# Kernel optimization log

Hardware: AMD Instinct MI355X
Metric: run time of the kernel (lower is better)

Reference implementation:

```python
import jax, jax.numpy as jnp
from jax import lax
import numpy as np

D_MODEL = 1024
BATCH = 2
SEQ = 8192
DEPTH = 1
DEC_BATCH = 128
DEC_SEQ = 8
PAST_LEN = 2048
PAGE_SIZE = 128

H_FOX = 8
DH_FOX = 64
FOX_BLOCK = 128
FOX_BIAS_CENTER = 2.0
H_GLA = 4
DK_GLA = 64
DV_GLA = 128
GLA_GATE_RANK = 16
GLA_TAU = 16.0
GLA_CHUNK = 64
N_MEM = 256
H_MEM = 4
DH_MEM = D_MODEL // H_MEM
N_KEYS = 128
N_EXPERTS = N_KEYS * N_KEYS
H_PEER = 8
D_KEY = 256
PEER_TOPK = 16
PEER_BLOCK = 256

EPS = 1e-6
NEG_INF = -1e30
FOX_W = H_FOX * DH_FOX
GLA_KW = H_GLA * DK_GLA
GLA_VW = H_GLA * DV_GLA
MIX_W = FOX_W + GLA_VW
IN_SIZES = (FOX_W, FOX_W, FOX_W, H_FOX, GLA_KW, GLA_KW, GLA_VW, GLA_GATE_RANK, GLA_VW)
D_IN = sum(IN_SIZES)


def rmsnorm(x, g):
    xf = x.astype(jnp.float32)
    y = xf * lax.rsqrt(jnp.mean(xf * xf, axis=-1, keepdims=True) + EPS)
    return (y * g.astype(jnp.float32)).astype(x.dtype)


def mixer_inputs(h, w_in, b_fox_f, w_gla_gate2, b_gla_gate):
    B, L, _ = h.shape
    splits = [int(s) for s in np.cumsum(IN_SIZES)[:-1]]
    fq, fk, fv, ff, gq, gk, gv, gg, gr = jnp.split(h @ w_in, splits, axis=-1)
    fq = fq.reshape(B, L, H_FOX, DH_FOX)
    fk = fk.reshape(B, L, H_FOX, DH_FOX)
    fv = fv.reshape(B, L, H_FOX, DH_FOX)
    logf = jax.nn.log_sigmoid((ff + b_fox_f).astype(jnp.float32))
    gq = gq.reshape(B, L, H_GLA, DK_GLA) * (DK_GLA ** -0.5)
    gk = gk.reshape(B, L, H_GLA, DK_GLA)
    gv = gv.reshape(B, L, H_GLA, DV_GLA)
    z = (gg @ w_gla_gate2 + b_gla_gate).astype(jnp.float32)
    log_a = (jax.nn.log_sigmoid(z) / GLA_TAU).reshape(B, L, H_GLA, DK_GLA)
    return fq, fk, fv, logf, gq, gk, gv, log_a, gr


def fox_prompt(q, k, v, logf):
    B, L, H, Dh = q.shape
    scale = Dh ** -0.5
    c_t = jnp.cumsum(logf, axis=1).transpose(0, 2, 1)
    nb = L // FOX_BLOCK
    qb = q.reshape(B, nb, FOX_BLOCK, H, Dh).transpose(1, 0, 2, 3, 4)
    cb = c_t.reshape(B, H, nb, FOX_BLOCK).transpose(2, 0, 1, 3)
    starts = jnp.arange(nb, dtype=jnp.int32) * FOX_BLOCK
    k_pos = jnp.arange(L, dtype=jnp.int32)

    def block(args):
        qi, ci, s0 = args
        s = jnp.einsum('bqhd,bkhd->bhqk', qi, k).astype(jnp.float32) * scale
        s = s + ci[..., :, None] - c_t[:, :, None, :]
        q_pos = s0 + jnp.arange(FOX_BLOCK, dtype=jnp.int32)
        s = jnp.where(k_pos[None, :] <= q_pos[:, None], s, NEG_INF)
        p = jax.nn.softmax(s, axis=-1).astype(v.dtype)
        return jnp.einsum('bhqk,bkhd->bqhd', p, v)

    o = lax.map(block, (qb, cb, starts))
    return o.transpose(1, 0, 2, 3, 4).reshape(B, L, H * Dh)


def fox_sample(q, k, v, logf, k_past, v_past, logf_past):
    B, L, H, Dh = q.shape
    P = k_past.shape[1]
    scale = Dh ** -0.5
    c_past = jnp.cumsum(logf_past.astype(jnp.float32), axis=1).transpose(0, 2, 1)
    c_new = c_past[:, :, -1:] + jnp.cumsum(logf, axis=1).transpose(0, 2, 1)
    s_past = jnp.einsum('bqhd,bkhd->bhqk', q, k_past).astype(jnp.float32) * scale
    s_past = s_past + c_new[..., :, None] - c_past[:, :, None, :]
    s_new = jnp.einsum('bqhd,bkhd->bhqk', q, k).astype(jnp.float32) * scale
    s_new = s_new + c_new[..., :, None] - c_new[:, :, None, :]
    s_new = jnp.where(jnp.tril(jnp.ones((L, L), dtype=bool)), s_new, NEG_INF)
    p = jax.nn.softmax(jnp.concatenate([s_past, s_new], axis=-1), axis=-1).astype(v.dtype)
    o = jnp.einsum('bhqk,bkhd->bqhd', p[..., :P], v_past) + jnp.einsum('bhqk,bkhd->bqhd', p[..., P:], v)
    return o.reshape(B, L, H * Dh)


def gla_chunk_size(L):
    return GLA_CHUNK if L % GLA_CHUNK == 0 else L


def gla_chunked(q, k, v, log_a, s0, chunk):
    B, L, H, dk = q.shape
    dv = v.shape[-1]
    n = L // chunk

    def blk(t):
        return t.astype(jnp.float32).reshape(B, n, chunk, H, t.shape[-1]).transpose(0, 3, 1, 2, 4)

    q, k, v, la = blk(q), blk(k), blk(v), blk(log_a)
    b = jnp.cumsum(la, axis=3)
    b_last = b[:, :, :, -1:, :]
    q_dec = q * jnp.exp(b)
    att = jnp.einsum('bhncd,bhnsd->bhncs', q_dec, k * jnp.exp(-b))
    att = jnp.where(jnp.tril(jnp.ones((chunk, chunk), dtype=bool)), att, 0.0)
    o_intra = jnp.einsum('bhncs,bhnse->bhnce', att, v)
    chunk_kv = jnp.einsum('bhnsd,bhnse->nbhde', k * jnp.exp(b_last - b), v)
    decay = jnp.exp(b_last[:, :, :, 0, :]).transpose(2, 0, 1, 3)

    def step(S, inp):
        dec, kv = inp
        return dec[..., None] * S + kv, S

    s_final, s_prev = lax.scan(step, s0.astype(jnp.float32), (decay, chunk_kv))
    o_inter = jnp.einsum('bhncd,nbhde->bhnce', q_dec, s_prev)
    o = (o_intra + o_inter).transpose(0, 2, 3, 1, 4).reshape(B, L, H, dv)
    return o, s_final


def mix_out(fox_o, gla_o, gr, g_gla_out, w_out):
    B, L = fox_o.shape[:2]
    gla_n = rmsnorm(gla_o, g_gla_out.reshape(H_GLA, DV_GLA)).reshape(B, L, GLA_VW)
    gla_n = gla_n * jax.nn.silu(gr.astype(jnp.float32))
    merged = jnp.concatenate([fox_o, gla_n.astype(fox_o.dtype)], axis=-1)
    return merged @ w_out


def memory_kv(mem, g_mem, w_mem_k, w_mem_v):
    B, M, _ = mem.shape
    m = rmsnorm(mem, g_mem)
    return (m @ w_mem_k).reshape(B, M, H_MEM, DH_MEM), (m @ w_mem_v).reshape(B, M, H_MEM, DH_MEM)


def cross_attn(h, mk, mv, w_q, w_o):
    B, L, _ = h.shape
    q = (h @ w_q).reshape(B, L, H_MEM, DH_MEM)
    s = jnp.einsum('blhd,bmhd->bhlm', q, mk).astype(jnp.float32) * (DH_MEM ** -0.5)
    p = jax.nn.softmax(s, axis=-1).astype(mv.dtype)
    o = jnp.einsum('bhlm,bmhd->blhd', p, mv).reshape(B, L, H_MEM * DH_MEM)
    return o @ w_o


def peer_ffn(h, w_q, subkeys, u, v):
    shp = h.shape
    hf = h.reshape(-1, shp[-1])
    T = hf.shape[0]
    pad = (-T) % PEER_BLOCK
    hp = jnp.pad(hf, ((0, pad), (0, 0))).reshape(-1, PEER_BLOCK, shp[-1])

    def block(hb):
        q = (hb @ w_q).reshape(PEER_BLOCK, H_PEER, 2, D_KEY // 2)
        s1 = jnp.einsum('thd,kd->thk', q[:, :, 0], subkeys[0]).astype(jnp.float32)
        s2 = jnp.einsum('thd,kd->thk', q[:, :, 1], subkeys[1]).astype(jnp.float32)
        v1, i1 = lax.top_k(s1, PEER_TOPK)
        v2, i2 = lax.top_k(s2, PEER_TOPK)
        cand = (v1[..., :, None] + v2[..., None, :]).reshape(PEER_BLOCK, H_PEER, PEER_TOPK * PEER_TOPK)
        sc, ci = lax.top_k(cand, PEER_TOPK)
        e = (jnp.take_along_axis(i1, ci // PEER_TOPK, axis=-1) * N_KEYS
             + jnp.take_along_axis(i2, ci % PEER_TOPK, axis=-1))
        g = jax.nn.softmax(sc, axis=-1)
        a = jax.nn.gelu(jnp.einsum('thkd,td->thk', u[e], hb).astype(jnp.float32))
        w = (g * a).astype(hb.dtype)
        return jnp.einsum('thk,thkd->td', w, v[e])

    out = lax.map(block, hp).reshape(-1, shp[-1])[:T]
    return out.reshape(shp)


def setup_inputs(seed: int = 0) -> dict:
    key = jax.random.key(seed)
    ks = iter(jax.random.split(key, 32))

    def nrm(shape, scale):
        return jax.random.normal(next(ks), shape, jnp.float32) * scale

    def gain(shape):
        return 1.0 + nrm(shape, 0.02)

    n_pages = PAST_LEN // PAGE_SIZE
    n_pool = (DEC_BATCH * n_pages * 5) // 4
    x_prompt = nrm((BATCH, SEQ, D_MODEL), 1.0)
    x_sample = nrm((DEC_BATCH, DEC_SEQ, D_MODEL), 1.0)
    cache_fox_k = nrm((DEPTH, n_pool, PAGE_SIZE, H_FOX, DH_FOX), 1.0)
    cache_fox_v = nrm((DEPTH, n_pool, PAGE_SIZE, H_FOX, DH_FOX), 1.0)
    cache_fox_logf = jax.nn.log_sigmoid(FOX_BIAS_CENTER + nrm((DEPTH, n_pool, PAGE_SIZE, H_FOX), 1.0))
    state_gla = nrm((DEPTH, DEC_BATCH, H_GLA, DK_GLA, DV_GLA), 1.0)
    cache_mem_k = nrm((DEPTH, DEC_BATCH, N_MEM, H_MEM, DH_MEM), 1.0)
    cache_mem_v = nrm((DEPTH, DEC_BATCH, N_MEM, H_MEM, DH_MEM), 1.0)
    page_table = jax.random.permutation(next(ks), n_pool)[:DEC_BATCH * n_pages]
    page_table = page_table.reshape(DEC_BATCH, n_pages).astype(jnp.int32)
    mem_prompt = nrm((BATCH, N_MEM, D_MODEL), 1.0)
    return {
        'x_prompt': x_prompt,
        'x_sample': x_sample,
        'cache_fox_k': cache_fox_k,
        'cache_fox_v': cache_fox_v,
        'cache_fox_logf': cache_fox_logf,
        'state_gla': state_gla,
        'cache_mem_k': cache_mem_k,
        'cache_mem_v': cache_mem_v,
        'page_table': page_table,
        'mem_prompt': mem_prompt,
        'g_mix': gain((DEPTH, D_MODEL)),
        'w_in': nrm((DEPTH, D_MODEL, D_IN), D_MODEL ** -0.5),
        'b_fox_f': FOX_BIAS_CENTER + nrm((DEPTH, H_FOX), 0.1),
        'w_gla_gate2': nrm((DEPTH, GLA_GATE_RANK, GLA_KW), GLA_GATE_RANK ** -0.5),
        'b_gla_gate': nrm((DEPTH, GLA_KW), 0.1),
        'g_gla_out': gain((DEPTH, GLA_VW)),
        'w_out': nrm((DEPTH, MIX_W, D_MODEL), MIX_W ** -0.5),
        'g_cross': gain((DEPTH, D_MODEL)),
        'g_mem': gain((DEPTH, D_MODEL)),
        'w_mem_k': nrm((DEPTH, D_MODEL, H_MEM * DH_MEM), D_MODEL ** -0.5),
        'w_mem_v': nrm((DEPTH, D_MODEL, H_MEM * DH_MEM), D_MODEL ** -0.5),
        'w_cross_q': nrm((DEPTH, D_MODEL, H_MEM * DH_MEM), D_MODEL ** -0.5),
        'w_cross_o': nrm((DEPTH, H_MEM * DH_MEM, D_MODEL), D_MODEL ** -0.5),
        'g_ffn': gain((DEPTH, D_MODEL)),
        'peer_w_q': nrm((DEPTH, D_MODEL, H_PEER * D_KEY), D_MODEL ** -0.5),
        'peer_subkeys': nrm((DEPTH, 2, N_KEYS, D_KEY // 2), (D_KEY // 2) ** -0.5),
        'peer_u': nrm((DEPTH, N_EXPERTS, D_MODEL), D_MODEL ** -0.5),
        'peer_v': nrm((DEPTH, N_EXPERTS, D_MODEL), D_MODEL ** -0.5),
        'g_final': gain((D_MODEL,)),
    }


def reference(x_prompt, x_sample, cache_fox_k, cache_fox_v, cache_fox_logf, state_gla,
              cache_mem_k, cache_mem_v, page_table, mem_prompt, g_mix, w_in, b_fox_f,
              w_gla_gate2, b_gla_gate, g_gla_out, w_out, g_cross, g_mem, w_mem_k, w_mem_v,
              w_cross_q, w_cross_o, g_ffn, peer_w_q, peer_subkeys, peer_u, peer_v, g_final):
    xp, xs = x_prompt, x_sample
    Bp, Lp = xp.shape[:2]
    Bs, Ls = xs.shape[:2]
    fk_p, fv_p, fl_p, gs_p, mk_p, mv_p = [], [], [], [], [], []
    fk_s, fv_s, fl_s, gs_s = [], [], [], []
# ... rest of the reference not shown
```

## Files before the change

kernel.hip:

```cpp
#define PH_MAX 13
#include <hip/hip_runtime.h>
#include <cstdio>
#include <cstdint>

namespace pg8 {
#define PG8_LAS __attribute__((address_space(3)))
typedef unsigned short bf16_t;
typedef short bf16x8 __attribute__((ext_vector_type(8)));
typedef float f32x4 __attribute__((ext_vector_type(4)));
typedef unsigned u32x4 __attribute__((ext_vector_type(4)));
typedef unsigned u32x2 __attribute__((ext_vector_type(2)));
constexpr int BM = 256, BK = 64, HALF = 128, HTB = HALF * BK * 2  , STAGE_BYTES = 8 * HTB, NXCD = 8, WGM = 8;

__host__ __device__ __forceinline__ int lds_byte(int r, int c) { const int st = (r >> 4) * 2 + (c >> 5), rr = r & 15, cc = c & 31, ob = rr * 64 + cc * 2; return st * 1024 + (ob ^ (((ob >> 9) & 1) << 5)); }
__host__ __device__ __forceinline__ void stage_rc(int b, int& R, int& C) { const int st = b / 1024, sb = b % 1024, swz = sb ^ (((sb >> 9) & 1) << 5); R = (st >> 1) * 16 + swz / 64; C = (st & 1) * 32 + (swz % 64) / 2; }

struct Unit { int pm, pn; };
struct Gemm { const bf16_t* A; const bf16_t* Bt; int lda, ldb, K; };

struct StaticOrder {
    int nM, nN, nwg, G, c;
    __host__ __device__ void init(int M, int N, int G_, int c_) { nM = M / BM; nN = N / BM; nwg = nM * nN; G = G_; c = c_; }
    __host__ __device__ bool next(int i, Unit& u) const {
        const long L = (long)i * G + c; if (L >= nwg) return false;
// ... 100 lines not shown
}
}

#define GAS __attribute__((address_space(1)))
#define LAS __attribute__((address_space(3)))
typedef unsigned short bf16;
typedef unsigned v4u __attribute__((ext_vector_type(4)));
typedef unsigned v2u __attribute__((ext_vector_type(2)));
typedef float f32x4 __attribute__((ext_vector_type(4)));
typedef float f32x2 __attribute__((ext_vector_type(2)));
typedef float f32x16 __attribute__((ext_vector_type(16)));
typedef short bf16x8 __attribute__((ext_vector_type(8)));
typedef short s16x4 __attribute__((ext_vector_type(4)));
typedef GAS unsigned gu32;
#define RLX_AGENT __ATOMIC_RELAXED, __HIP_MEMORY_SCOPE_AGENT
#define LDS_WAIT() asm volatile("s_waitcnt lgkmcnt(0)" ::: "memory")
#define VM_WAIT() asm volatile("s_waitcnt vmcnt(0)" ::: "memory")
__device__ __forceinline__ unsigned f2bf(float f) { unsigned u = __builtin_bit_cast(unsigned, f); return (u + 0x7fffu + ((u >> 16) & 1u)) >> 16; }
__device__ __forceinline__ unsigned pk2(float lo, float hi) { return f2bf(lo) | (f2bf(hi) << 16); }
__device__ __forceinline__ float bf2f(unsigned short b) { return __builtin_bit_cast(float, (unsigned)b << 16); }
__device__ __forceinline__ float bflo(unsigned u) { return __builtin_bit_cast(float, u << 16); }
__device__ __forceinline__ float bfhi(unsigned u) { return __builtin_bit_cast(float, u & 0xffff0000u); }


__device__ __forceinline__ int lane_id() { int r; asm volatile("v_mbcnt_lo_u32_b32 %0, -1, 0\n\tv_mbcnt_hi_u32_b32 %0, -1, %0" : "=v"(r)); return r; }
#define TID_IS_ZERO(wave_) ((wave_) == 0 && lane_id() == 0)
#define XB_TMO      128
#define XB_XCNT(j)  (256  + 64 * (j))
#define XB_XSUB(j)  (1280 + 64 * (j))
#define XB_XGEN(j)  (2304 + 64 * (j))
#define XB_TOP      3328
#define XB_TOPGEN   3392
#define XCD_BAR_WORDS 3456
#define XB_SPIN_CAP (1u << 18)

__device__ __forceinline__ unsigned xb_ld(unsigned* p)              { return __hip_atomic_load(p, __ATOMIC_RELAXED, __HIP_MEMORY_SCOPE_AGENT); }
__device__ __forceinline__ unsigned xb_add(unsigned* p, unsigned v) { return __hip_atomic_fetch_add(p, v, __ATOMIC_RELAXED, __HIP_MEMORY_SCOPE_AGENT); }
__device__ __forceinline__ unsigned xb_xcc_id() { return (unsigned)__builtin_amdgcn_s_getreg((3 << 11) | 20) & 0xFu; }
#define XB_SPIN(cond, bar) do { unsigned _sp = 0; while (cond) { __builtin_amdgcn_s_sleep(1); \
    if ((++_sp & 255u) == 0u) { if (xb_ld(&(bar)[XB_TMO])) break; if (_sp > XB_SPIN_CAP) { atomicAdd(&(bar)[XB_TMO], 1u); break; } } } } while (0)

struct XcdBarrier {
    unsigned* bar; unsigned x; int wave;
    volatile LAS unsigned* st;
};

// ... 179 lines not shown
#pragma unroll
                    for (int n = 0; n < 2; ++n) { const int col = col0 + bj * 128 + n * 16; f32x4 v = acc[ai][bj][m][n];
                        if (rsq) { v[0] *= rs; v[1] *= rs; v[2] *= rs; v[3] *= rs; }
                        if (r0) v += *(const f32x4*)(rp + col);
                        if (d32) *(f32x4*)(d32 + (size_t)row * ld32 + col) = v;
                        if (ssq) ss += (v[0] * v[0] + v[1] * v[1]) + (v[2] * v[2] + v[3] * v[3]);
                        if (d16) { f32x4 w = v; if (gcol) w = w * *(const f32x4*)(gcol + col);
                            v2u o; o.x = pg8::cvt_pk_bf16(w[0] * sc16, w[1] * sc16); o.y = pg8::cvt_pk_bf16(w[2] * sc16, w[3] * sc16); *(v2u*)(d16 + (size_t)row * ld16 + col) = o; } }
                if (ssq) { ss += __shfl_xor(ss, 16); ss += __shfl_xor(ss, 32); if (fq == 0) atomicAdd(ssq + row, ss); } }
    }
};
struct EpiInProj {
    static constexpr bool PERM = false, AFTER_DRAIN = false;
    float* out; unsigned char* ws; const float* bff;
    __device__ __forceinline__ void operator()(const f32x4 (&acc)[2][2][4][2], const Unit& u, int wr, int wc, int fr, int fq) const {
        const int pn = u.pn; const bool smp = u.pm >= 64;
        int row0 = u.pm * 256 + wr * 64 + fr;
        int orow0 = (smp ? (u.pm - 64) * 256 : u.pm * 256) + wr * 64 + fr;
        asm volatile("" : "+v"(row0), "+v"(orow0));
        float* d32 = nullptr; int ld32 = 0; bool d32_grp = false; bf16* d16 = nullptr; int ld16 = 0; float s32 = 1.f, s16 = 1.f; int cb = 0;
        if (pn < 2) { d16 = (bf16*)(ws + WS_QF); ld16 = 512; s16 = C2F; cb = pn * 256; }
        else if (pn < 4) { d32 = out + (smp ? O_FKS : O_FKP); ld32 = 512; d32_grp = true; d16 = (bf16*)(ws + WS_KF); ld16 = 512; cb = (pn - 2) * 256; }
        else if (pn < 6) { d32 = out + (smp ? O_FVS : O_FVP); ld32 = 512; d32_grp = true; d16 = (bf16*)(ws + WS_VF); ld16 = 512; cb = (pn - 4) * 256; }
        else if (pn == 6) { d32 = (float*)(ws + WS_GQ); ld32 = 256; s32 = 0.125f; }
        else if (pn == 7) { d32 = (float*)(ws + WS_GK); ld32 = 256; }
        else if (pn < 10) { d32 = (float*)(ws + WS_GV); ld32 = 512; cb = (pn - 8) * 256; }
        else if (pn < 12) { d32 = (float*)(ws + WS_GR); ld32 = 512; cb = (pn - 10) * 256; }
        if (pn < 12) {
#pragma unroll
            for (int ai = 0; ai < 2; ++ai)
#pragma unroll
                for (int m = 0; m < 4; ++m) { const int row = row0 + ai * 128 + m * 16, orow = orow0 + ai * 128 + m * 16;
#pragma unroll
                    for (int bj = 0; bj < 2; ++bj)
#pragma unroll
                        for (int n = 0; n < 2; ++n) { const int col = cb + wc * 32 + fq * 4 + bj * 128 + n * 16; const f32x4 v = acc[ai][bj][m][n];
                            if (d32) *(f32x4*)(d32 + (size_t)(d32_grp ? orow : row) * ld32 + col) = v * s32;
                            if (d16) { v2u o; o.x = pg8::cvt_pk_bf16(v[0] * s16, v[1] * s16); o.y = pg8::cvt_pk_bf16(v[2] * s16, v[3] * s16); *(v2u*)(d16 + (size_t)row * ld16 + col) = o; } } }
        } else {
            if (wc == 0) {
                float* lf = out + (smp ? O_LFS : O_LFP); float* ggp = (float*)(ws + WS_GG);
#pragma unroll
                for (int ai = 0; ai < 2; ++ai)
#pragma unroll
                    for (int m = 0; m < 4; ++m) { const int row = row0 + ai * 128 + m * 16, orow = orow0 + ai * 128 + m * 16;
#pragma unroll
                        for (int n = 0; n < 2; ++n) { const int col = n * 16 + fq * 4; const f32x4 v = acc[ai][0][m][n];
                            if (col < 8) { f32x4 o; const f32x4 b = *(const f32x4*)(bff + col);
                                o[0] = log_sigmoid(v[0] + b[0]); o[1] = log_sigmoid(v[1] + b[1]); o[2] = log_sigmoid(v[2] + b[2]); o[3] = log_sigmoid(v[3] + b[3]);
                                *(f32x4*)(lf + (size_t)orow * 8 + col) = o; }
// ... 153 lines not shown
    for (int e = F.tid; e < nt * 16; e += NTHR) GGS[e] = gg[(size_t)row0 * 16 + e];
    const int dk = F.tid & 63; float wc[16];
#pragma unroll
    for (int r = 0; r < 16; ++r) wc[r] = w2[r * 256 + h * 64 + dk];
    const float bb = bg[h * 64 + dk];
    __syncthreads();
    for (int t = F.tid >> 6; t < nt; t += 8) { float z = bb;
#pragma unroll
        for (int q = 0; q < 4; ++q) { const f32x4 g4 = *(const LAS f32x4*)(GGS + t * 16 + 4 * q); z += g4.x * wc[4 * q] + g4.y * wc[4 * q + 1] + g4.z * wc[4 * q + 2] + g4.w * wc[4 * q + 3]; }
        LA[t * 64 + dk] = log_sigmoid(z) * (1.f / 16.f); }
}
__device__ __forceinline__ void gla_cumsum64(const Frame& F, LAS float* LA, LAS float* SEG) {
    const int dk = F.lane, w = F.wave; float v[8]; float run = 0.f;
#pragma unroll
    for (int i = 0; i < 8; ++i) { run += LA[(8 * w + i) * 64 + dk]; v[i] = run; }
    SEG[w * 64 + dk] = run;
    __syncthreads();
    float pre = 0.f;
    for (int j = 0; j < w; ++j) pre += SEG[j * 64 + dk];
#pragma unroll
    for (int i = 0; i < 8; ++i) LA[(8 * w + i) * 64 + dk] = v[i] + pre;
    __syncthreads();
}
__device__ __forceinline__ void gla_g1_unit(const Frame& F, const Args& a, int u) {
    unsigned char* ws = a.ws;
    const int b = u >> 9, h = (u >> 7) & 3, n = u & 127; const int row0 = b * SEQ + n * 64;
    LAS float* LA = (LAS float*)F.lds; LAS float* KR = LA + 4096; LAS float* SEG = KR + 4096; LAS float* GGS = SEG + 512; LAS float* VS = GGS + 1024;
#pragma unroll
    for (int i = 0; i < 16; ++i) { const int e = F.tid + NTHR * i; VS[e] = ((const float*)(ws + WS_GV))[(size_t)(row0 + (e >> 7)) * 512 + h * 128 + (e & 127)]; }
    float gkv[8];
#pragma unroll
    for (int i = 0; i < 8; ++i) { const int e = F.tid + NTHR * i; gkv[i] = ((const float*)(ws + WS_GK))[(size_t)(row0 + (e >> 6)) * 256 + h * 64 + (e & 63)]; }
    gla_gate_tile(F, (const float*)(ws + WS_GG), (const float*)a.in[I_WG2], (const float*)a.in[I_BG], row0, h, 64, LA, GGS);
    __syncthreads();
    gla_cumsum64(F, LA, SEG);
    if (F.tid < 64) ((float*)(ws + WS_GDEC))[(size_t)((b * 4 + h) * 128 + n) * 64 + F.tid] = __expf(LA[63 * 64 + F.tid]);
    float* bbuf = (float*)(ws + WS_BB);
#pragma unroll
    for (int i = 0; i < 8; ++i) { const int e = F.tid + NTHR * i; const int t = e >> 6, dk = e & 63; const float bb = LA[e]; bbuf[(size_t)(row0 + t) * 256 + h * 64 + dk] = bb;
        KR[e] = gkv[i] * __expf(LA[63 * 64 + dk] - bb); }
    __syncthreads();
    {
        const int dvq = F.tid & 31, dkq = F.tid >> 5; float acc[4][4];
#pragma unroll
        for (int i = 0; i < 4; ++i)
#pragma unroll
            for (int j = 0; j < 4; ++j) acc[i][j] = 0.f;
#pragma unroll 8
        for (int t = 0; t < 64; ++t) { const f32x4 v4 = *(const LAS f32x4*)(VS + t * 128 + 4 * dvq), k4 = *(const LAS f32x4*)(KR + t * 64 + 4 * dkq);
#pragma unroll
            for (int i = 0; i < 4; ++i)
#pragma unroll
                for (int j = 0; j < 4; ++j) acc[i][j] += k4[i] * v4[j]; }
        float* kv = (float*)(ws + WS_GKV) + ((size_t)((b * 4 + h) * 128 + n) * 64 + 4 * dkq) * 128 + 4 * dvq;
#pragma unroll
        for (int i = 0; i < 4; ++i) *(f32x4*)(kv + (size_t)i * 128) = (f32x4){acc[i][0], acc[i][1], acc[i][2], acc[i][3]};
    }
    __syncthreads();
}
__device__ __forceinline__ void gla_scan(const Frame& F, const Args& a) {
    int tid = F.wave * 64 + lane_id(); asm volatile("" : "+v"(tid));
    if (tid >= 256) return;
    for (int e = F.vcu * 256 + tid; e < 65536; e += F.G * 256) {
    const int bh = e >> 13, dk = (e >> 7) & 63, dv = e & 127;
    float* kv = (float*)(a.ws + WS_GKV) + ((size_t)bh * 128 * 64 + dk) * 128 + dv; const float* dc = (const float*)(a.ws + WS_GDEC) + (size_t)bh * 128 * 64 + dk;
    float S = 0.f;
    for (int n0 = 0; n0 < 128; n0 += 8) { float kvv[8], dd[8];
#pragma unroll
        for (int j = 0; j < 8; ++j) { kvv[j] = kv[(size_t)(n0 + j) * 8192]; dd[j] = dc[(size_t)(n0 + j) * 64]; }
#pragma unroll
        for (int j = 0; j < 8; ++j) { kv[(size_t)(n0 + j) * 8192] = S; S = dd[j] * S + kvv[j]; } }
    a.out[O_GSP + (size_t)bh * 8192 + dk * 128 + dv] = S;
    }
}
__device__ __forceinline__ float silu(float x) { return x / (1.f + __expf(-x)); }
__device__ __forceinline__ void gla_sample_unit(const Frame& F, const Args& a, int u) {
    unsigned char* ws = a.ws;
    const int bs = u >> 2, h = u & 3; const int row0 = TP + bs * LS;
    LAS float* LA = (LAS float*)F.lds; LAS float* BL = LA + 512; LAS float* QD = BL + 64; LAS float* KI = QD + 512; LAS float* KR = KI + 512; LAS float* ATT = KR + 512; LAS float* OP = ATT + 64; LAS float* VS = OP + 4096;
    gla_gate_tile(F, (const float*)(ws + WS_GG), (const float*)a.in[I_WG2], (const float*)a.in[I_BG], row0, h, 8, LA, VS + 1024);
#pragma unroll
    for (int i = 0; i < 2; ++i) { const int e = F.tid + NTHR * i; VS[e] = ((const float*)(ws + WS_GV))[(size_t)(row0 + (e >> 7)) * 512 + h * 128 + (e & 127)]; }
    __syncthreads();
    if (F.tid < 64) { float run = 0.f;
#pragma unroll
        for (int t = 0; t < 8; ++t) { run += LA[t * 64 + F.tid]; LA[t * 64 + F.tid] = run; } BL[F.tid] = run; }
    __syncthreads();
    { const int e = F.tid, t = e >> 6, dk = e & 63; const float bb = LA[e];
      const float q = ((const float*)(ws + WS_GQ))[(size_t)(row0 + t) * 256 + h * 64 + dk], k = ((const float*)(ws + WS_GK))[(size_t)(row0 + t) * 256 + h * 64 + dk];
      QD[e] = q * __expf(bb); KI[e] = k * __expf(-bb); KR[e] = k * __expf(BL[dk] - bb); }
    __syncthreads();
    if (F.tid < 64) { const int t = F.tid >> 3, s = F.tid & 7; float acc = 0.f;
        if (s <= t) { for (int dk = 0; dk < 64; ++dk) acc += QD[t * 64 + dk] * KI[s * 64 + dk]; }
        ATT[F.tid] = acc; }
    const int dv = F.tid & 127, dkg = F.tid >> 7;
    {
        const float* st = (const float*)a.in[I_SGLA] + ((size_t)(bs * 4 + h) * 64 + dkg * 16) * 128 + dv;
        float S0[16];
#pragma unroll
        for (int i = 0; i < 16; ++i) S0[i] = st[(size_t)i * 128];
#pragma unroll
        for (int t = 0; t < 8; ++t) { float o = 0.f;
#pragma unroll
            for (int i = 0; i < 16; ++i) o += QD[t * 64 + dkg * 16 + i] * S0[i];
            OP[(dkg * 8 + t) * 128 + dv] = o; }
        float* so = a.out + O_GSS + ((size_t)(bs * 4 + h) * 64 + dkg * 16) * 128 + dv;
#pragma unroll
        for (int i = 0; i < 16; ++i) { float sn = __expf(BL[dkg * 16 + i]) * S0[i];
#pragma unroll
            for (int t = 0; t < 8; ++t) sn += KR[t * 64 + dkg * 16 + i] * VS[t * 128 + dv];
            so[(size_t)i * 128] = sn; }
    }
    __syncthreads();
    {
        const int t = F.wave; float o[2]; float ss = 0.f;
#pragma unroll
        for (int j = 0; j < 2; ++j) { const int d = 2 * F.lane + j; float v = OP[(0 * 8 + t) * 128 + d] + OP[(1 * 8 + t) * 128 + d] + OP[(2 * 8 + t) * 128 + d] + OP[(3 * 8 + t) * 128 + d];
            for (int s = 0; s <= t; ++s) v += ATT[t * 8 + s] * VS[s * 128 + d];
            o[j] = v; ss += v * v; }
        const float r = rsqrtf(wave_sum(ss) * (1.f / 128.f) + EPS);
        const float* ggo = (const float*)a.in[I_GGO] + h * 128 + 2 * F.lane; const float* gr = (const float*)(ws + WS_GR) + (size_t)(row0 + t) * 512 + h * 128 + 2 * F.lane;
        const float y0 = o[0] * r * ggo[0] * silu(gr[0]), y1 = o[1] * r * ggo[1] * silu(gr[1]);
        *(unsigned*)((bf16*)(ws + WS_MERGED) + (size_t)(row0 + t) * DM + 512 + h * 128 + 2 * F.lane) = pk2(y0, y1);
    }
    __syncthreads();
}


typedef short v4i16_t __attribute__((ext_vector_type(4)));
__device__ __forceinline__ s16x4 lds_tr16(LAS unsigned char* p) { return __builtin_bit_cast(s16x4, __builtin_amdgcn_ds_read_tr16_b64_v4i16((LAS v4i16_t*)p)); }
__device__ __forceinline__ int crow(int r, int hi) { return (r & 3) + 8 * (r >> 2) + 4 * hi; }
__device__ __forceinline__ float fexp2(float x) { return __builtin_amdgcn_exp2f(x); }
constexpr float FOX_SKIP = 160.f;


__device__ __forceinline__ void fox_norms_item(const Frame& F, const bf16* QF, const bf16* KF, const float* logf, float* FN, float* LC, float* BT, int item) {
    const int bh = item >> 5, qb = item & 31, b = bh >> 3, h = bh & 7;
    float qm = 0.f, km = 0.f;
    const float* lp = logf + ((size_t)b * SEQ + qb * 256 + 4 * F.lane) * 8 + h;
    const float l0 = lp[0], l1 = lp[8], l2 = lp[16], l3 = lp[24];
#pragma unroll
    for (int i = 0; i < 4; ++i) { const size_t row = (size_t)b * SEQ + qb * 256 + i * 64 + F.lane;
        const v4u* qp = (const v4u*)(QF + row * 512 + h * 64); const v4u* kp = (const v4u*)(KF + row * 512 + h * 64); float qs = 0.f, ks = 0.f;
#pragma unroll
        for (int c = 0; c < 8; ++c) { const v4u q = qp[c], k = kp[c];
#pragma unroll
            for (int j = 0; j < 4; ++j) { qs += bflo(q[j]) * bflo(q[j]) + bfhi(q[j]) * bfhi(q[j]); ks += bflo(k[j]) * bflo(k[j]) + bfhi(k[j]) * bfhi(k[j]); } }
        qm = fmaxf(qm, qs); km = fmaxf(km, ks); }
#pragma unroll
    for (int o = 1; o < 64; o <<= 1) { qm = fmaxf(qm, __shfl_xor(qm, o)); km = fmaxf(km, __shfl_xor(km, o)); }
    const float c0 = l0, c1 = c0 + l1, c2 = c1 + l2, c3 = c2 + l3; float v = c3;
#pragma unroll
    for (int o = 1; o < 64; o <<= 1) { const float t = __shfl_up(v, o); if (F.lane >= o) v += t; }
    const float ex = v - c3;
// ... 344 lines not shown
    dec_park<64>(w, CB + F.wave * WSTR, ln);
    __syncthreads();
    dec_combine<64>(F.wave * 64 + ln, CB, (bf16*)(ws + WS_MERGED) + (size_t)(TP + bs * LS) * DM + h * 64, DM);
    __syncthreads();
}
__device__ __forceinline__ void cross_sample_unit(const Frame& F, const Args& a, int u) {
    unsigned char* ws = a.ws; const int bs = u >> 2, h = u & 3;
    LAS float* PL = (LAS float*)F.lds + F.wave * DEC_PL; LAS float* CB = (LAS float*)F.lds + 8 * DEC_PL; constexpr int WSTR = 16 + 8 * 256;
    bf16x8 qa[8]; dec_load_q<256>(qa, (const bf16*)(ws + WS_QC) + (size_t)(TP + bs * LS) * DM + h * 256, DM, F.lane);
    DecW<256> w; dec_init(w);
    const float* Kb = (const float*)a.in[I_CMK] + ((size_t)(bs * 256 + F.wave * 32) * 4 + h) * 256; const float* Vb = (const float*)a.in[I_CMV] + ((size_t)(bs * 256 + F.wave * 32) * 4 + h) * 256;
#pragma unroll 1
    for (int c = 0; c < 2; ++c) dec_chunk<256, 1, 0>(w, qa, Kb + (size_t)c * 16 * 1024, Vb + (size_t)c * 16 * 1024, 1024, nullptr, 0.f, PL, F.lane);
    dec_park<256>(w, CB + F.wave * WSTR, F.lane);
    __syncthreads();
    dec_combine<256>(F.tid, CB, (bf16*)(ws + WS_OC) + (size_t)(TP + bs * LS) * DM + h * 256, DM);
    __syncthreads();
}


__device__ __forceinline__ void gla_g3_unit(const Frame& F, const Args& a, int u) {
    unsigned char* ws = a.ws;
    const int b = u >> 9, h = (u >> 7) & 3, n = u & 127; const int row0 = b * SEQ + n * 64;
    LAS float* QDT = (LAS float*)F.lds; LAS float* KIT = QDT + 4352; LAS float* LA = KIT + 4352; LAS float* ATT = LA; LAS float* VS = LA + 4352; LAS float* SP = VS + 8192;
#pragma unroll
    for (int i = 0; i < 16; ++i) { const int e = F.tid + NTHR * i; VS[e] = ((const float*)(ws + WS_GV))[(size_t)(row0 + (e >> 7)) * 512 + h * 128 + (e & 127)];
        SP[e] = ((const float*)(ws + WS_GKV))[((size_t)((b * 4 + h) * 128 + n) * 64) * 128 + e]; }
#pragma unroll
    for (int i = 0; i < 8; ++i) { const int e = F.tid + NTHR * i, t = e >> 6, dk = e & 63; const size_t gi = (size_t)(row0 + t) * 256 + h * 64 + dk;
        const float bb = ((const float*)(ws + WS_BB))[gi];
        QDT[dk * 68 + t] = ((const float*)(ws + WS_GQ))[gi] * __expf(bb); KIT[dk * 68 + t] = ((const float*)(ws + WS_GK))[gi] * __expf(-bb); }
    __syncthreads();
    {
        const int tp = F.tid & 31, sq = F.tid >> 5; float acc[2][4];
#pragma unroll
        for (int i = 0; i < 2; ++i)
#pragma unroll
            for (int j = 0; j < 4; ++j) acc[i][j] = 0.f;
        if (4 * sq <= 2 * tp + 1) {
#pragma unroll 8
            for (int dk = 0; dk < 64; ++dk) { const f32x2 q2 = *(const LAS f32x2*)(QDT + dk * 68 + 2 * tp); const f32x4 k4 = *(const LAS f32x4*)(KIT + dk * 68 + 4 * sq);
#pragma unroll
                for (int j = 0; j < 4; ++j) { acc[0][j] += q2.x * k4[j]; acc[1][j] += q2.y * k4[j]; } }
        }
#pragma unroll
        for (int j = 0; j < 4; ++j) { const int s = 4 * sq + j; f32x2 o; o.x = (s <= 2 * tp) ? acc[0][j] : 0.f; o.y = (s <= 2 * tp + 1) ? acc[1][j] : 0.f; *(LAS f32x2*)(ATT + s * 68 + 2 * tp) = o; }
    }
    __syncthreads();
    {
        const int dvq = F.tid & 31, tq = F.tid >> 5; float acc[4][4];
#pragma unroll
        for (int i = 0; i < 4; ++i)
#pragma unroll
            for (int j = 0; j < 4; ++j) acc[i][j] = 0.f;
#pragma unroll 8
        for (int s = 0; s < 64; ++s) { const f32x4 v4 = *(const LAS f32x4*)(VS + s * 128 + 4 * dvq), a4 = *(const LAS f32x4*)(ATT + s * 68 + 4 * tq);
#pragma unroll
            for (int i = 0; i < 4; ++i)
#pragma unroll
                for (int j = 0; j < 4; ++j) acc[i][j] += a4[i] * v4[j]; }
#pragma unroll 8
        for (int dk = 0; dk < 64; ++dk) { const f32x4 v4 = *(const LAS f32x4*)(SP + dk * 128 + 4 * dvq), a4 = *(const LAS f32x4*)(QDT + dk * 68 + 4 * tq);
#pragma unroll
            for (int i = 0; i < 4; ++i)
#pragma unroll
                for (int j = 0; j < 4; ++j) acc[i][j] += a4[i] * v4[j]; }
        __syncthreads();
#pragma unroll
        for (int i = 0; i < 4; ++i) *(LAS f32x4*)(VS + (4 * tq + i) * 128 + 4 * dvq) = (f32x4){acc[i][0], acc[i][1], acc[i][2], acc[i][3]};
    }
    __syncthreads();
#pragma unroll
    for (int rr = 0; rr < 8; ++rr) { const int t = F.wave * 8 + rr; const float v0 = VS[t * 128 + F.lane], v1 = VS[t * 128 + 64 + F.lane];
        const float r = rsqrtf(wave_sum(v0 * v0 + v1 * v1) * (1.f / 128.f) + EPS);
        const float* ggo = (const float*)a.in[I_GGO] + h * 128; const float* gr = (const float*)(ws + WS_GR) + (size_t)(row0 + t) * 512 + h * 128;
        bf16* mo = (bf16*)(ws + WS_MERGED) + (size_t)(row0 + t) * DM + 512 + h * 128;
        mo[F.lane] = (bf16)f2bf(v0 * r * ggo[F.lane] * silu(gr[F.lane])); mo[64 + F.lane] = (bf16)f2bf(v1 * r * ggo[64 + F.lane] * silu(gr[64 + F.lane])); }
    __syncthreads();
}

struct EpiSoftmaxP {
    static constexpr bool PERM = false, AFTER_DRAIN = true;
    const LAS unsigned long long* argp;
    __device__ __forceinline__ void fused(f32x4 (&acc)[2][2][4][2], const Unit&, int wr, int wc, int fr, int fq, PG8_LAS unsigned char* lds, int wid, int lane) const {
        LAS float* PM = (LAS float*)lds; LAS float* PS = PM + 1024;
        const int ub = (int)blockIdx.x; const int ldp = DM;
        bf16* P = (bf16*)((unsigned char*)ld_ptr(argp + N_INPUTS + 1) + WS_PC) + ((size_t)((ub >> 7) & 1) * SEQ + (ub & 31) * 256) * DM + ((ub >> 5) & 3) * 256;
        { int t2 = lane_id(); asm volatile("" : "+v"(t2)); fr = t2 & 15; fq = (t2 >> 4) & 3; }
#pragma unroll
        for (int ai = 0; ai < 2; ++ai)
#pragma unroll
            for (int m = 0; m < 4; ++m) { float mx = -INFINITY;
#pragma unroll
                for (int bj = 0; bj < 2; ++bj)
#pragma unroll
                    for (int n = 0; n < 2; ++n) { const f32x4 x = acc[ai][bj][m][n]; mx = fmaxf(mx, fmaxf(fmaxf(x[0], x[1]), fmaxf(x[2], x[3]))); }
                mx = fmaxf(mx, __shfl_xor(mx, 16)); mx = fmaxf(mx, __shfl_xor(mx, 32));
                if (fq == 0) PM[(ai * 128 + wr * 64 + m * 16 + fr) * 4 + wc] = mx; }
// ... 212 lines not shown
    const bf16* ap = A + (size_t)(tm * 64 + fr) * lda + w * 128 + 8 * fq;
    const bf16* bp = Bt + (size_t)(tn * 64 + fr) * ldb + w * 128 + 8 * fq;
    v4u af[4][4], bfr[4][4];
#pragma unroll
    for (int m = 0; m < 4; ++m)
#pragma unroll
        for (int ks = 0; ks < 4; ++ks) { af[m][ks] = *(const v4u*)(ap + (size_t)(16 * m) * lda + ks * 32); bfr[m][ks] = *(const v4u*)(bp + (size_t)(16 * m) * ldb + ks * 32); }
    f32x4 acc[4][4];
#pragma unroll
    for (int m = 0; m < 4; ++m)
#pragma unroll
        for (int n = 0; n < 4; ++n) acc[m][n] = (f32x4){0.f, 0.f, 0.f, 0.f};
#pragma unroll
    for (int ks = 0; ks < 4; ++ks)
#pragma unroll
        for (int m = 0; m < 4; ++m)
#pragma unroll
            for (int n = 0; n < 4; ++n) acc[m][n] = __builtin_amdgcn_mfma_f32_16x16x32_bf16(__builtin_bit_cast(bf16x8, bfr[n][ks]), __builtin_bit_cast(bf16x8, af[m][ks]), acc[m][n], 0, 0, 0);
    LAS float* PS = (LAS float*)F.lds + w * 4096;
#pragma unroll
    for (int m = 0; m < 4; ++m)
#pragma unroll
        for (int n = 0; n < 4; ++n) *(LAS f32x4*)(PS + (16 * m + fr) * 64 + 4 * ((4 * n + fq) ^ fr)) = acc[m][n];
    __syncthreads();
    {
        const int row = F.tid >> 3, c8 = (F.tid & 7) * 8; const LAS float* PR = (const LAS float*)F.lds + row * 64;
        const int ch0 = 4 * (((F.tid & 7) * 2) ^ (row & 15)), ch1 = 4 * (((F.tid & 7) * 2 + 1) ^ (row & 15));
        f32x4 s0 = *(const LAS f32x4*)(PR + ch0), s1 = *(const LAS f32x4*)(PR + ch1);
#pragma unroll
        for (int ww = 1; ww < 8; ++ww) { s0 += *(const LAS f32x4*)(PR + ww * 4096 + ch0); s1 += *(const LAS f32x4*)(PR + ww * 4096 + ch1); }
        float v[8] = {s0.x, s0.y, s0.z, s0.w, s1.x, s1.y, s1.z, s1.w};
        E(tm * 64 + row, tn * 64 + c8, v, F.tid);
    }
    __syncthreads();
}
struct EpiSk {
    float* d32; int ld32; bf16* d16; int ld16; float sc16;
    const float* res; int ldr;
    const float* gcol; float* ssq; const float* rsq;
    __device__ __forceinline__ void operator()(int row, int col, float (&v)[8], int tid) const {
        if (rsq) { const float rs = rsqrtf(rsq[row] * (1.f / 1024.f) + EPS);
#pragma unroll
            for (int i = 0; i < 8; ++i) v[i] *= rs; }
        if (res) { const f32x4 a = *(const f32x4*)(res + (size_t)row * ldr + col), b = *(const f32x4*)(res + (size_t)row * ldr + col + 4);
            v[0] += a.x; v[1] += a.y; v[2] += a.z; v[3] += a.w; v[4] += b.x; v[5] += b.y; v[6] += b.z; v[7] += b.w; }
        if (d32) { *(f32x4*)(d32 + (size_t)row * ld32 + col) = (f32x4){v[0], v[1], v[2], v[3]}; *(f32x4*)(d32 + (size_t)row * ld32 + col + 4) = (f32x4){v[4], v[5], v[6], v[7]}; }
        if (ssq) { float ss = 0.f;
#pragma unroll
            for (int i = 0; i < 8; ++i) ss += v[i] * v[i];
            ss += __shfl_xor(ss, 1); ss += __shfl_xor(ss, 2); ss += __shfl_xor(ss, 4);
            if ((tid & 7) == 0) atomicAdd(ssq + row, ss); }
        if (d16) { float w8[8];
#pragma unroll
            for (int i = 0; i < 8; ++i) w8[i] = v[i];
            if (gcol) { const f32x4 a = *(const f32x4*)(gcol + col), b = *(const f32x4*)(gcol + col + 4); w8[0] *= a.x; w8[1] *= a.y; w8[2] *= a.z; w8[3] *= a.w; w8[4] *= b.x; w8[5] *= b.y; w8[6] *= b.z; w8[7] *= b.w; }
            v4u o; o.x = pg8::cvt_pk_bf16(w8[0] * sc16, w8[1] * sc16); o.y = pg8::cvt_pk_bf16(w8[2] * sc16, w8[3] * sc16); o.z = pg8::cvt_pk_bf16(w8[4] * sc16, w8[5] * sc16); o.w = pg8::cvt_pk_bf16(w8[6] * sc16, w8[7] * sc16);
            *(v4u*)(d16 + (size_t)row * ld16 + col) = o; }
// ... 261 lines not shown
```

Measured before the change: 1.656 ms.

## Store GLA projections as bf16 and run GLA chunk matmuls on MFMA

```diff
diff --git a/kernel.hip b/kernel.hip
--- a/kernel.hip
+++ b/kernel.hip
@@ -146,6 +146,15 @@
 __device__ __forceinline__ float bflo(unsigned u) { return __builtin_bit_cast(float, u << 16); }
 __device__ __forceinline__ float bfhi(unsigned u) { return __builtin_bit_cast(float, u & 0xffff0000u); }
 
+
+typedef short v4i16_t __attribute__((ext_vector_type(4)));
+__device__ __forceinline__ s16x4 lds_tr16(LAS unsigned char* p) { return __builtin_bit_cast(s16x4, __builtin_amdgcn_ds_read_tr16_b64_v4i16((LAS v4i16_t*)p)); }
+__device__ __forceinline__ int crow(int r, int hi) { return (r & 3) + 8 * (r >> 2) + 4 * hi; }
+__device__ __forceinline__ void lds_barrier() { asm volatile("s_waitcnt lgkmcnt(0)\n\ts_barrier" ::: "memory"); }
+
+struct BfPtr { const unsigned short* p; __device__ __forceinline__ float operator[](size_t i) const { return __builtin_bit_cast(float, (unsigned)p[i] << 16); }
+               __device__ __forceinline__ BfPtr operator+(size_t o) const { return BfPtr{p + o}; } };
+#define GLD(ptr) (BfPtr{(const unsigned short*)(ptr)})
 
 __device__ __forceinline__ int lane_id() { int r; asm volatile("v_mbcnt_lo_u32_b32 %0, -1, 0\n\tv_mbcnt_hi_u32_b32 %0, -1, %0" : "=v"(r)); return r; }
 #define TID_IS_ZERO(wave_) ((wave_) == 0 && lane_id() == 0)
@@ -371,10 +380,10 @@
         if (pn < 2) { d16 = (bf16*)(ws + WS_QF); ld16 = 512; s16 = C2F; cb = pn * 256; }
         else if (pn < 4) { d32 = out + (smp ? O_FKS : O_FKP); ld32 = 512; d32_grp = true; d16 = (bf16*)(ws + WS_KF); ld16 = 512; cb = (pn - 2) * 256; }
         else if (pn < 6) { d32 = out + (smp ? O_FVS : O_FVP); ld32 = 512; d32_grp = true; d16 = (bf16*)(ws + WS_VF); ld16 = 512; cb = (pn - 4) * 256; }
-        else if (pn == 6) { d32 = (float*)(ws + WS_GQ); ld32 = 256; s32 = 0.125f; }
-        else if (pn == 7) { d32 = (float*)(ws + WS_GK); ld32 = 256; }
-        else if (pn < 10) { d32 = (float*)(ws + WS_GV); ld32 = 512; cb = (pn - 8) * 256; }
-        else if (pn < 12) { d32 = (float*)(ws + WS_GR); ld32 = 512; cb = (pn - 10) * 256; }
+        else if (pn == 6) { d16 = (bf16*)(ws + WS_GQ); ld16 = 256; s16 = 0.125f; }
+        else if (pn == 7) { d16 = (bf16*)(ws + WS_GK); ld16 = 256; }
+        else if (pn < 10) { d16 = (bf16*)(ws + WS_GV); ld16 = 512; cb = (pn - 8) * 256; }
+        else if (pn < 12) { d16 = (bf16*)(ws + WS_GR); ld16 = 512; cb = (pn - 10) * 256; }
         if (pn < 12) {
 #pragma unroll
             for (int ai = 0; ai < 2; ++ai)
@@ -574,39 +583,46 @@
     for (int i = 0; i < 8; ++i) LA[(8 * w + i) * 64 + dk] = v[i] + pre;
     __syncthreads();
 }
+template <int SB>
+__device__ __forceinline__ bf16x8 tr_frag(LAS unsigned char* base, int ks) {
+    const s16x4 lo = lds_tr16(base + ks * 16 * SB), hi4 = lds_tr16(base + ks * 16 * SB + 8 * SB);
+    return (bf16x8){lo[0], lo[1], lo[2], lo[3], hi4[0], hi4[1], hi4[2], hi4[3]};
+}
+__device__ __forceinline__ bf16x8 row_frag(const LAS unsigned char* rowp, int ks, int hi) {
+    const v2u lo = *(const LAS v2u*)(rowp + (16 * ks + 4 * hi) * 2), hi2 = *(const LAS v2u*)(rowp + (16 * ks + 8 + 4 * hi) * 2);
+    return __builtin_bit_cast(bf16x8, (v4u){lo.x, lo.y, hi2.x, hi2.y});
+}
 __device__ __forceinline__ void gla_g1_unit(const Frame& F, const Args& a, int u) {
     unsigned char* ws = a.ws;
     const int b = u >> 9, h = (u >> 7) & 3, n = u & 127; const int row0 = b * SEQ + n * 64;
-    LAS float* LA = (LAS float*)F.lds; LAS float* KR = LA + 4096; LAS float* SEG = KR + 4096; LAS float* GGS = SEG + 512; LAS float* VS = GGS + 1024;
-#pragma unroll
-    for (int i = 0; i < 16; ++i) { const int e = F.tid + NTHR * i; VS[e] = ((const float*)(ws + WS_GV))[(size_t)(row0 + (e >> 7)) * 512 + h * 128 + (e & 127)]; }
+    LAS float* LA = (LAS float*)F.lds; LAS float* SEG = LA + 4096; LAS float* GGS = SEG + 512; LAS unsigned char* KRB = F.lds + 22528; LAS unsigned char* VSB = F.lds + 34816;
+    v4u vq[2];
+#pragma unroll
+    for (int i = 0; i < 2; ++i) { const int c = F.tid + NTHR * i; vq[i] = *(const v4u*)((const bf16*)(ws + WS_GV) + (size_t)(row0 + (c >> 4)) * 512 + h * 128 + (c & 15) * 8); }
     float gkv[8];
 #pragma unroll
-    for (int i = 0; i < 8; ++i) { const int e = F.tid + NTHR * i; gkv[i] = ((const float*)(ws + WS_GK))[(size_t)(row0 + (e >> 6)) * 256 + h * 64 + (e & 63)]; }
+    for (int i = 0; i < 8; ++i) { const int e = F.tid + NTHR * i; gkv[i] = GLD(ws + WS_GK)[(size_t)(row0 + (e >> 6)) * 256 + h * 64 + (e & 63)]; }
     gla_gate_tile(F, (const float*)(ws + WS_GG), (const float*)a.in[I_WG2], (const float*)a.in[I_BG], row0, h, 64, LA, GGS);
+#pragma unroll
+    for (int i = 0; i < 2; ++i) { const int c = F.tid + NTHR * i; *(LAS v4u*)(VSB + (c >> 4) * 320 + (c & 15) * 16) = vq[i]; }
     __syncthreads();
     gla_cumsum64(F, LA, SEG);
     if (F.tid < 64) ((float*)(ws + WS_GDEC))[(size_t)((b * 4 + h) * 128 + n) * 64 + F.tid] = __expf(LA[63 * 64 + F.tid]);
     float* bbuf = (float*)(ws + WS_BB);
 #pragma unroll
     for (int i = 0; i < 8; ++i) { const int e = F.tid + NTHR * i; const int t = e >> 6, dk = e & 63; const float bb = LA[e]; bbuf[(size_t)(row0 + t) * 256 + h * 64 + dk] = bb;
-        KR[e] = gkv[i] * __expf(LA[63 * 64 + dk] - bb); }
-    __syncthreads();
-    {
-        const int dvq = F.tid & 31, dkq = F.tid >> 5; float acc[4][4];
-#pragma unroll
-        for (int i = 0; i < 4; ++i)
-#pragma unroll
-            for (int j = 0; j < 4; ++j) acc[i][j] = 0.f;
-#pragma unroll 8
-        for (int t = 0; t < 64; ++t) { const f32x4 v4 = *(const LAS f32x4*)(VS + t * 128 + 4 * dvq), k4 = *(const LAS f32x4*)(KR + t * 64 + 4 * dkq);
-#pragma unroll
-            for (int i = 0; i < 4; ++i)
-#pragma unroll
-                for (int j = 0; j < 4; ++j) acc[i][j] += k4[i] * v4[j]; }
-        float* kv = (float*)(ws + WS_GKV) + ((size_t)((b * 4 + h) * 128 + n) * 64 + 4 * dkq) * 128 + 4 * dvq;
-#pragma unroll
-        for (int i = 0; i < 4; ++i) *(f32x4*)(kv + (size_t)i * 128) = (f32x4){acc[i][0], acc[i][1], acc[i][2], acc[i][3]};
+        *(LAS unsigned short*)(KRB + t * 192 + dk * 2) = (unsigned short)f2bf(gkv[i] * __expf(LA[63 * 64 + dk] - bb)); }
+    __syncthreads();
+    {
+        const int lane = F.lane, r32 = lane & 31, hi = lane >> 5, mb = F.wave >> 2, nb = F.wave & 3;
+        const int tb = (4 * hi + ((lane & 15) >> 2)), tc = (16 * ((lane >> 4) & 1) + 4 * (lane & 3)) * 2;
+        LAS unsigned char* abase = KRB + tb * 192 + tc + 64 * mb; LAS unsigned char* bbase = VSB + tb * 320 + tc + 64 * nb;
+        f32x16 acc = {};
+#pragma unroll
+        for (int ks = 0; ks < 4; ++ks) acc = __builtin_amdgcn_mfma_f32_32x32x16_bf16(tr_frag<192>(abase, ks), tr_frag<320>(bbase, ks), acc, 0, 0, 0);
+        float* kv = (float*)(ws + WS_GKV) + ((size_t)((b * 4 + h) * 128 + n) * 64 + 32 * mb) * 128 + 32 * nb + r32;
+#pragma unroll
+        for (int r = 0; r < 16; ++r) kv[(size_t)crow(r, hi) * 128] = acc[r];
     }
     __syncthreads();
 }
@@ -632,14 +648,14 @@
     LAS float* LA = (LAS float*)F.lds; LAS float* BL = LA + 512; LAS float* QD = BL + 64; LAS float* KI = QD + 512; LAS float* KR = KI + 512; LAS float* ATT = KR + 512; LAS float* OP = ATT + 64; LAS float* VS = OP + 4096;
     gla_gate_tile(F, (const float*)(ws + WS_GG), (const float*)a.in[I_WG2], (const float*)a.in[I_BG], row0, h, 8, LA, VS + 1024);
 #pragma unroll
-    for (int i = 0; i < 2; ++i) { const int e = F.tid + NTHR * i; VS[e] = ((const float*)(ws + WS_GV))[(size_t)(row0 + (e >> 7)) * 512 + h * 128 + (e & 127)]; }
+    for (int i = 0; i < 2; ++i) { const int e = F.tid + NTHR * i; VS[e] = GLD(ws + WS_GV)[(size_t)(row0 + (e >> 7)) * 512 + h * 128 + (e & 127)]; }
     __syncthreads();
     if (F.tid < 64) { float run = 0.f;
 #pragma unroll
         for (int t = 0; t < 8; ++t) { run += LA[t * 64 + F.tid]; LA[t * 64 + F.tid] = run; } BL[F.tid] = run; }
     __syncthreads();
     { const int e = F.tid, t = e >> 6, dk = e & 63; const float bb = LA[e];
-      const float q = ((const float*)(ws + WS_GQ))[(size_t)(row0 + t) * 256 + h * 64 + dk], k = ((const float*)(ws + WS_GK))[(size_t)(row0 + t) * 256 + h * 64 + dk];
+      const float q = GLD(ws + WS_GQ)[(size_t)(row0 + t) * 256 + h * 64 + dk], k = GLD(ws + WS_GK)[(size_t)(row0 + t) * 256 + h * 64 + dk];
       QD[e] = q * __expf(bb); KI[e] = k * __expf(-bb); KR[e] = k * __expf(BL[dk] - bb); }
     __syncthreads();
     if (F.tid < 64) { const int t = F.tid >> 3, s = F.tid & 7; float acc = 0.f;
@@ -671,7 +687,7 @@
             for (int s = 0; s <= t; ++s) v += ATT[t * 8 + s] * VS[s * 128 + d];
             o[j] = v; ss += v * v; }
         const float r = rsqrtf(wave_sum(ss) * (1.f / 128.f) + EPS);
-        const float* ggo = (const float*)a.in[I_GGO] + h * 128 + 2 * F.lane; const float* gr = (const float*)(ws + WS_GR) + (size_t)(row0 + t) * 512 + h * 128 + 2 * F.lane;
+        const float* ggo = (const float*)a.in[I_GGO] + h * 128 + 2 * F.lane; const BfPtr gr = GLD(ws + WS_GR) + ((size_t)(row0 + t) * 512 + h * 128 + 2 * F.lane);
         const float y0 = o[0] * r * ggo[0] * silu(gr[0]), y1 = o[1] * r * ggo[1] * silu(gr[1]);
         *(unsigned*)((bf16*)(ws + WS_MERGED) + (size_t)(row0 + t) * DM + 512 + h * 128 + 2 * F.lane) = pk2(y0, y1);
     }
@@ -679,9 +695,6 @@
 }
 
 
-typedef short v4i16_t __attribute__((ext_vector_type(4)));
-__device__ __forceinline__ s16x4 lds_tr16(LAS unsigned char* p) { return __builtin_bit_cast(s16x4, __builtin_amdgcn_ds_read_tr16_b64_v4i16((LAS v4i16_t*)p)); }
-__device__ __forceinline__ int crow(int r, int hi) { return (r & 3) + 8 * (r >> 2) + 4 * hi; }
 __device__ __forceinline__ float fexp2(float x) { return __builtin_amdgcn_exp2f(x); }
 constexpr float FOX_SKIP = 160.f;
 
@@ -1072,58 +1085,51 @@
 __device__ __forceinline__ void gla_g3_unit(const Frame& F, const Args& a, int u) {
     unsigned char* ws = a.ws;
     const int b = u >> 9, h = (u >> 7) & 3, n = u & 127; const int row0 = b * SEQ + n * 64;
-    LAS float* QDT = (LAS float*)F.lds; LAS float* KIT = QDT + 4352; LAS float* LA = KIT + 4352; LAS float* ATT = LA; LAS float* VS = LA + 4352; LAS float* SP = VS + 8192;
-#pragma unroll
-    for (int i = 0; i < 16; ++i) { const int e = F.tid + NTHR * i; VS[e] = ((const float*)(ws + WS_GV))[(size_t)(row0 + (e >> 7)) * 512 + h * 128 + (e & 127)];
-        SP[e] = ((const float*)(ws + WS_GKV))[((size_t)((b * 4 + h) * 128 + n) * 64) * 128 + e]; }
-#pragma unroll
-    for (int i = 0; i < 8; ++i) { const int e = F.tid + NTHR * i, t = e >> 6, dk = e & 63; const size_t gi = (size_t)(row0 + t) * 256 + h * 64 + dk;
-        const float bb = ((const float*)(ws + WS_BB))[gi];
-        QDT[dk * 68 + t] = ((const float*)(ws + WS_GQ))[gi] * __expf(bb); KIT[dk * 68 + t] = ((const float*)(ws + WS_GK))[gi] * __expf(-bb); }
-    __syncthreads();
-    {
-        const int tp = F.tid & 31, sq = F.tid >> 5; float acc[2][4];
-#pragma unroll
-        for (int i = 0; i < 2; ++i)
-#pragma unroll
-            for (int j = 0; j < 4; ++j) acc[i][j] = 0.f;
-        if (4 * sq <= 2 * tp + 1) {
-#pragma unroll 8
-            for (int dk = 0; dk < 64; ++dk) { const f32x2 q2 = *(const LAS f32x2*)(QDT + dk * 68 + 2 * tp); const f32x4 k4 = *(const LAS f32x4*)(KIT + dk * 68 + 4 * sq);
-#pragma unroll
-                for (int j = 0; j < 4; ++j) { acc[0][j] += q2.x * k4[j]; acc[1][j] += q2.y * k4[j]; } }
-        }
-#pragma unroll
-        for (int j = 0; j < 4; ++j) { const int s = 4 * sq + j; f32x2 o; o.x = (s <= 2 * tp) ? acc[0][j] : 0.f; o.y = (s <= 2 * tp + 1) ? acc[1][j] : 0.f; *(LAS f32x2*)(ATT + s * 68 + 2 * tp) = o; }
-    }
-    __syncthreads();
-    {
-        const int dvq = F.tid & 31, tq = F.tid >> 5; float acc[4][4];
-#pragma unroll
-        for (int i = 0; i < 4; ++i)
-#pragma unroll
-            for (int j = 0; j < 4; ++j) acc[i][j] = 0.f;
-#pragma unroll 8
-        for (int s = 0; s < 64; ++s) { const f32x4 v4 = *(const LAS f32x4*)(VS + s * 128 + 4 * dvq), a4 = *(const LAS f32x4*)(ATT + s * 68 + 4 * tq);
-#pragma unroll
-            for (int i = 0; i < 4; ++i)
-#pragma unroll
-                for (int j = 0; j < 4; ++j) acc[i][j] += a4[i] * v4[j]; }
-#pragma unroll 8
-        for (int dk = 0; dk < 64; ++dk) { const f32x4 v4 = *(const LAS f32x4*)(SP + dk * 128 + 4 * dvq), a4 = *(const LAS f32x4*)(QDT + dk * 68 + 4 * tq);
-#pragma unroll
-            for (int i = 0; i < 4; ++i)
-#pragma unroll
-                for (int j = 0; j < 4; ++j) acc[i][j] += a4[i] * v4[j]; }
-        __syncthreads();
-#pragma unroll
-        for (int i = 0; i < 4; ++i) *(LAS f32x4*)(VS + (4 * tq + i) * 128 + 4 * dvq) = (f32x4){acc[i][0], acc[i][1], acc[i][2], acc[i][3]};
-    }
-    __syncthreads();
-#pragma unroll
-    for (int rr = 0; rr < 8; ++rr) { const int t = F.wave * 8 + rr; const float v0 = VS[t * 128 + F.lane], v1 = VS[t * 128 + 64 + F.lane];
+    LAS unsigned char* KIB = F.lds; LAS unsigned char* ATTB = F.lds + 34816; LAS unsigned char* QDB = F.lds + 44032;
+    LAS unsigned char* VSB = F.lds + 53248; LAS unsigned char* SPB = F.lds + 73728; LAS float* OS = (LAS float*)(F.lds + 94208);
+#pragma unroll
+    for (int i = 0; i < 2; ++i) { const int c = F.tid + NTHR * i; *(LAS v4u*)(VSB + (c >> 4) * 320 + (c & 15) * 16) = *(const v4u*)((const bf16*)(ws + WS_GV) + (size_t)(row0 + (c >> 4)) * 512 + h * 128 + (c & 15) * 8); }
+#pragma unroll
+    for (int i = 0; i < 4; ++i) { const int c4 = F.tid + NTHR * i; const f32x4 sp = *(const f32x4*)((const float*)(ws + WS_GKV) + ((size_t)((b * 4 + h) * 128 + n) * 64) * 128 + 4 * c4);
+        v2u o; o.x = pg8::cvt_pk_bf16(sp.x, sp.y); o.y = pg8::cvt_pk_bf16(sp.z, sp.w); *(LAS v2u*)(SPB + (c4 >> 5) * 320 + (c4 & 31) * 8) = o; }
+#pragma unroll
+    for (int i = 0; i < 2; ++i) { const int c4 = F.tid + NTHR * i, t = c4 >> 4, d4 = (c4 & 15) * 4; const size_t gi = (size_t)(row0 + t) * 256 + h * 64 + d4;
+        const f32x4 bb = *(const f32x4*)((const float*)(ws + WS_BB) + gi);
+        const v2u qq = *(const v2u*)((const bf16*)(ws + WS_GQ) + gi), kk = *(const v2u*)((const bf16*)(ws + WS_GK) + gi);
+        v2u qo, ko; qo.x = pg8::cvt_pk_bf16(bflo(qq.x) * __expf(bb.x), bfhi(qq.x) * __expf(bb.y)); qo.y = pg8::cvt_pk_bf16(bflo(qq.y) * __expf(bb.z), bfhi(qq.y) * __expf(bb.w));
+        ko.x = pg8::cvt_pk_bf16(bflo(kk.x) * __expf(-bb.x), bfhi(kk.x) * __expf(-bb.y)); ko.y = pg8::cvt_pk_bf16(bflo(kk.y) * __expf(-bb.z), bfhi(kk.y) * __expf(-bb.w));
+        *(LAS v2u*)(QDB + t * 144 + d4 * 2) = qo; *(LAS v2u*)(KIB + t * 144 + d4 * 2) = ko; }
+    __syncthreads();
+    {
+        const int lane = F.lane, r32 = lane & 31, hi = lane >> 5;
+        if (F.wave < 4) { const int tb = F.wave >> 1, sb = F.wave & 1; f32x16 acc = {};
+            if (sb <= tb) {
+                const LAS unsigned char* qrow = QDB + (32 * tb + r32) * 144; const LAS unsigned char* krow = KIB + (32 * sb + r32) * 144;
+#pragma unroll
+                for (int ks = 0; ks < 4; ++ks) acc = __builtin_amdgcn_mfma_f32_32x32x16_bf16(row_frag(qrow, ks, hi), row_frag(krow, ks, hi), acc, 0, 0, 0);
+            }
+#pragma unroll
+            for (int r = 0; r < 16; ++r) { const int t = 32 * tb + crow(r, hi), s2 = 32 * sb + r32; *(LAS unsigned short*)(ATTB + t * 144 + s2 * 2) = (unsigned short)f2bf(s2 <= t ? acc[r] : 0.f); }
+        }
+    }
+    __syncthreads();
+    {
+        const int lane = F.lane, r32 = lane & 31, hi = lane >> 5, tb = F.wave >> 2, nb = F.wave & 3;
+        const int trb = (4 * hi + ((lane & 15) >> 2)) * 320 + (16 * ((lane >> 4) & 1) + 4 * (lane & 3)) * 2 + 64 * nb;
+        const LAS unsigned char* arow = ATTB + (32 * tb + r32) * 144; const LAS unsigned char* qrow = QDB + (32 * tb + r32) * 144;
+        f32x16 acc = {};
+#pragma unroll
+        for (int ks = 0; ks < 4; ++ks) acc = __builtin_amdgcn_mfma_f32_32x32x16_bf16(row_frag(arow, ks, hi), tr_frag<320>(VSB + trb, ks), acc, 0, 0, 0);
+#pragma unroll
+        for (int ks = 0; ks < 4; ++ks) acc = __builtin_amdgcn_mfma_f32_32x32x16_bf16(row_frag(qrow, ks, hi), tr_frag<320>(SPB + trb, ks), acc, 0, 0, 0);
+#pragma unroll
+        for (int r = 0; r < 16; ++r) OS[(32 * tb + crow(r, hi)) * 128 + 32 * nb + r32] = acc[r];
+    }
+    __syncthreads();
+#pragma unroll
+    for (int rr = 0; rr < 8; ++rr) { const int t = F.wave * 8 + rr; const float v0 = OS[t * 128 + F.lane], v1 = OS[t * 128 + 64 + F.lane];
         const float r = rsqrtf(wave_sum(v0 * v0 + v1 * v1) * (1.f / 128.f) + EPS);
-        const float* ggo = (const float*)a.in[I_GGO] + h * 128; const float* gr = (const float*)(ws + WS_GR) + (size_t)(row0 + t) * 512 + h * 128;
+        const float* ggo = (const float*)a.in[I_GGO] + h * 128; const BfPtr gr = GLD(ws + WS_GR) + ((size_t)(row0 + t) * 512 + h * 128);
         bf16* mo = (bf16*)(ws + WS_MERGED) + (size_t)(row0 + t) * DM + 512 + h * 128;
         mo[F.lane] = (bf16)f2bf(v0 * r * ggo[F.lane] * silu(gr[F.lane])); mo[64 + F.lane] = (bf16)f2bf(v1 * r * ggo[64 + F.lane] * silu(gr[64 + F.lane])); }
     __syncthreads();
@@ -1382,7 +1388,7 @@
     for (int m = 0; m < 4; ++m)
 #pragma unroll
         for (int n = 0; n < 4; ++n) *(LAS f32x4*)(PS + (16 * m + fr) * 64 + 4 * ((4 * n + fq) ^ fr)) = acc[m][n];
-    __syncthreads();
+    lds_barrier();
     {
         const int row = F.tid >> 3, c8 = (F.tid & 7) * 8; const LAS float* PR = (const LAS float*)F.lds + row * 64;
         const int ch0 = 4 * (((F.tid & 7) * 2) ^ (row & 15)), ch1 = 4 * (((F.tid & 7) * 2 + 1) ^ (row & 15));
@@ -1392,7 +1398,7 @@
         float v[8] = {s0.x, s0.y, s0.z, s0.w, s1.x, s1.y, s1.z, s1.w};
         E(tm * 64 + row, tn * 64 + c8, v, F.tid);
     }
-    __syncthreads();
+    lds_barrier();
 }
 struct EpiSk {
     float* d32; int ld32; bf16* d16; int ld16; float sc16;
```

Measured after the change: 1.615 ms. 1.03x faster.
